# Kernel tuning notes

Measured on AMD Instinct MI355X. Metric: run time of the kernel, lower is better.

Reference implementation:

```python
import numpy as np
import jax
import jax.numpy as jnp
from jax import lax

D_MODEL = 1024
BATCH = 8
SEQ = 8192
DEPTH = 2
DEC_BATCH = 8
DEC_SEQ = 32
PAST_LEN = 4096

CHUNK = 64
Q_BLOCK = 128
N_EVEN = (DEPTH + 1) // 2
N_ODD = DEPTH // 2
RET_H = 4
RET_D = 128
RET_W = RET_H * RET_D
ROPE_BASE = 10000.0
FOX_H = 8
FOX_D = 64
FOX_W = FOX_H * FOX_D
AB_IN = 4 * RET_W + 3 * FOX_W + FOX_H
AB_OUT = RET_W + FOX_W
S5_GROUP = 16
S5_G = D_MODEL // S5_GROUP
S5_P = 64
DT_MIN = 1e-3
DT_MAX = 1e-1
MEM_LEN = 256
X_H = 4
X_D = D_MODEL // X_H
D_FF = 4 * D_MODEL
EPS = 1e-6
NEG_INF = -1e30
F32 = jnp.float32


def _rmsnorm(x, w):
    xf = x.astype(F32)
    y = xf * lax.rsqrt(jnp.mean(xf * xf, axis=-1, keepdims=True) + EPS)
    return y * w.astype(F32)


def _rotary(x, pos):
    half = x.shape[-1] // 2
    inv = ROPE_BASE ** (-jnp.arange(half, dtype=F32) / half)
    ang = pos.astype(F32)[:, None] * inv[None, :]
    cos = jnp.cos(ang)[None, :, None, :]
    sin = jnp.sin(ang)[None, :, None, :]
    xf = x.astype(F32)
    x1, x2 = xf[..., :half], xf[..., half:]
    return jnp.concatenate([x1 * cos - x2 * sin, x2 * cos + x1 * sin], axis=-1)


def _head_groupnorm(o, w):
    mu = jnp.mean(o, axis=-1, keepdims=True)
    var = jnp.mean(jnp.square(o - mu), axis=-1, keepdims=True)
    return (o - mu) * lax.rsqrt(var + EPS) * w.astype(F32)


def _retention(q, k, v, s0, chunk):
    B, T, H, d = q.shape
    n = T // chunk
    qc = q.reshape(B, n, chunk, H, d)
    kc = k.reshape(B, n, chunk, H, d)
    vc = v.reshape(B, n, chunk, H, d)
    lg = jnp.log(1.0 - 2.0 ** (-5.0 - jnp.arange(H, dtype=F32)))
    idx = jnp.arange(chunk, dtype=F32)
    dec_in = jnp.exp(lg[:, None, None] * jnp.abs(idx[:, None] - idx[None, :]))
    w_q = jnp.exp(lg[None, :] * (idx[:, None] + 1.0))
    w_k = jnp.exp(lg[None, :] * (chunk - 1.0 - idx[:, None]))
    scores = jnp.einsum('bnihd,bnjhd->bnhij', qc, kc) * dec_in
    intra = jnp.einsum('bnhij,bnjhe->bnihe', scores, vc)
    kv = jnp.einsum('bnjhd,bnjhe->nbhde', kc * w_k[:, :, None], vc)
    decay_chunk = jnp.exp(lg * chunk)[None, :, None, None]

    def step(s, kv_c):
        return s * decay_chunk + kv_c, s

    s_fin, s_before = lax.scan(step, s0, kv)
    inter = jnp.einsum('bnihd,nbhde->bnihe', qc * w_q[:, :, None], s_before)
    return (intra + inter).reshape(B, T, H, d), s_fin


def _fox_attend(q, k, v, cq, ck, qpos, kpos):
    s = jnp.einsum('bqhd,bkhd->bhqk', q, k).astype(F32) * (FOX_D ** -0.5)
    s = s + jnp.swapaxes(cq, 1, 2)[..., :, None] - jnp.swapaxes(ck, 1, 2)[..., None, :]
    s = jnp.where(kpos[None, :] <= qpos[:, None], s, NEG_INF)
    p = jax.nn.softmax(s, axis=-1)
    return jnp.einsum('bhqk,bkhd->bqhd', p.astype(v.dtype), v)


def _fox_prompt(q, k, v, logf):
    B, T, H, Dh = q.shape
    c = jnp.cumsum(logf, axis=1)
    kpos = jnp.arange(T)

    def block(i):
        start = i * Q_BLOCK
        qb = lax.dynamic_slice_in_dim(q, start, Q_BLOCK, axis=1)
        cb = lax.dynamic_slice_in_dim(c, start, Q_BLOCK, axis=1)
        return _fox_attend(qb, k, v, cb, c, start + jnp.arange(Q_BLOCK), kpos)

    out = lax.map(block, jnp.arange(T // Q_BLOCK))
    return jnp.moveaxis(out, 0, 1).reshape(B, T, H, Dh)


def _fox_sample(q, k, v, logf, k_past, v_past, logf_past):
    L = q.shape[1]
    P = k_past.shape[1]
    k_all = jnp.concatenate([k_past.astype(k.dtype), k], axis=1)
    v_all = jnp.concatenate([v_past.astype(v.dtype), v], axis=1)
    c = jnp.cumsum(jnp.concatenate([logf_past.astype(F32), logf], axis=1), axis=1)
    return _fox_attend(q, k_all, v_all, c[:, P:], c, P + jnp.arange(L), jnp.arange(P + L))


def _ab_mixer(h, pos, p, e, st):
    B, T, _ = h.shape
    z = h @ p['w_in_ab'][e]
    splits = [RET_W, 2 * RET_W, 3 * RET_W, 4 * RET_W,
              4 * RET_W + FOX_W, 4 * RET_W + 2 * FOX_W, 4 * RET_W + 3 * FOX_W]
    rq, rk, rv, rg, fq, fk, fv, fl = jnp.split(z, splits, axis=-1)
    rq = _rotary(rq.reshape(B, T, RET_H, RET_D), pos)
    rk = _rotary(rk.reshape(B, T, RET_H, RET_D), pos) * (RET_D ** -0.5)
    rv = rv.reshape(B, T, RET_H, RET_D).astype(F32)
    if st is None:
        s0 = jnp.zeros((B, RET_H, RET_D, RET_D), F32)
        blk = CHUNK
    else:
        s0 = st['ret'][e].astype(F32)
        blk = T
    ro, s_new = _retention(rq, rk, rv, s0, blk)
    ro = _head_groupnorm(ro, p['ret_gn_w'][e]).reshape(B, T, RET_W) * jax.nn.silu(rg.astype(F32))
    fq = fq.reshape(B, T, FOX_H, FOX_D)
    fk = fk.reshape(B, T, FOX_H, FOX_D)
    fv = fv.reshape(B, T, FOX_H, FOX_D)
    logf = jax.nn.log_sigmoid(fl.astype(F32) + p['b_fox_f'][e].astype(F32))
    if st is None:
        fo = _fox_prompt(fq, fk, fv, logf)
    else:
        fo = _fox_sample(fq, fk, fv, logf, st['fox_k'][e], st['fox_v'][e], st['fox_logf'][e])
    mixed = jnp.concatenate([ro.astype(h.dtype), fo.reshape(B, T, FOX_W).astype(h.dtype)], axis=-1)
    return mixed @ p['w_out_ab'][e], (s_new, fk, fv, logf)


def _s5_discretize(lam_re, lam_im, log_dt, b_re, b_im):
    lam_re = lam_re.astype(F32)
    lam_im = lam_im.astype(F32)
    dt = jnp.exp(log_dt.astype(F32))[:, None]
    mag = jnp.exp(lam_re * dt)
    a_re = mag * jnp.cos(lam_im * dt)
    a_im = mag * jnp.sin(lam_im * dt)
    den = lam_re * lam_re + lam_im * lam_im
    num_re = a_re - 1.0
    f_re = (num_re * lam_re + a_im * lam_im) / den
    f_im = (a_im * lam_re - num_re * lam_im) / den
    b_re = b_re.astype(F32)
    b_im = b_im.astype(F32)
    bb_re = f_re[..., None] * b_re - f_im[..., None] * b_im
    bb_im = f_re[..., None] * b_im + f_im[..., None] * b_re
    return a_re, a_im, bb_re, bb_im


def _s5_combine(e1, e2):
    a1r, a1i, b1r, b1i = e1
    a2r, a2i, b2r, b2i = e2
    return (a2r * a1r - a2i * a1i, a2r * a1i + a2i * a1r,
            a2r * b1r - a2i * b1i + b2r, a2r * b1i + a2i * b1r + b2i)


def _s5_mixer(h, p, o, st):
    B, T, _ = h.shape
    u = (h @ p['w_in_c'][o]).astype(F32).reshape(B, T, S5_G, S5_GROUP)
    a_re, a_im, bb_re, bb_im = _s5_discretize(p['s5_lambda_re'][o], p['s5_lambda_im'][o],
                                              p['s5_log_dt'][o], p['s5_b_re'][o], p['s5_b_im'][o])
    bu_re = jnp.einsum('gpc,btgc->btgp', bb_re, u)
    bu_im = jnp.einsum('gpc,btgc->btgp', bb_im, u)
    if st is not None:
        x0_re = st['s5_re'][o].astype(F32)
        x0_im = st['s5_im'][o].astype(F32)
        bu_re = bu_re.at[:, 0].add(a_re * x0_re - a_im * x0_im)
        bu_im = bu_im.at[:, 0].add(a_re * x0_im + a_im * x0_re)
    A_re = jnp.broadcast_to(a_re, bu_re.shape)
    A_im = jnp.broadcast_to(a_im, bu_im.shape)
    _, _, xr, xi = lax.associative_scan(_s5_combine, (A_re, A_im, bu_re, bu_im), axis=1)
    c_re = p['s5_c_re'][o].astype(F32)
    c_im = p['s5_c_im'][o].astype(F32)
    y = (jnp.einsum('gcp,btgp->btgc', c_re, xr) - jnp.einsum('gcp,btgp->btgc', c_im, xi)
         + p['s5_d'][o].astype(F32) * u)
    y = y.reshape(B, T, D_MODEL).astype(h.dtype)
    g = y @ p['w_glu'][o]
    out = g[..., :D_MODEL] * jax.nn.sigmoid(g[..., D_MODEL:])
    return out, (xr[:, -1], xi[:, -1])


def _memory_kv(mem, norm_w, w_k, w_v):
    B, M, _ = mem.shape
    m = _rmsnorm(mem, norm_w).astype(mem.dtype)
    return (m @ w_k).reshape(B, M, X_H, X_D), (m @ w_v).reshape(B, M, X_H, X_D)


def _cross_attn(h, mk, mv, w_q, w_o):
    B, T, _ = h.shape
    q = (h @ w_q).reshape(B, T, X_H, X_D)
    s = jnp.einsum('bthd,bmhd->bhtm', q, mk.astype(q.dtype)).astype(F32) * (X_D ** -0.5)
    pr = jax.nn.softmax(s, axis=-1)
    o = jnp.einsum('bhtm,bmhd->bthd', pr.astype(h.dtype), mv.astype(h.dtype))
    return o.reshape(B, T, D_MODEL) @ w_o


def _sq_relu_mlp(h, w_up, w_down):
    return jnp.square(jax.nn.relu(h @ w_up)) @ w_down


def _run_group(x, pos, p, mem=None, st=None):
    dt = x.dtype
    new = {'ret': [], 'fox_k': [], 'fox_v': [], 'fox_logf': [], 's5_re': [], 's5_im': [],
           'mem_k': [], 'mem_v': []}
    for layer in range(DEPTH):
        g = p['norm_w'][layer]
        h = _rmsnorm(x, g[0]).astype(dt)
        if layer % 2 == 0:
            mix, (s_ret, fk, fv, flf) = _ab_mixer(h, pos, p, layer // 2, st)
            new['ret'].append(s_ret)
            new['fox_k'].append(fk)
            new['fox_v'].append(fv)
            new['fox_logf'].append(flf)
        else:
            mix, (sr, si) = _s5_mixer(h, p, layer // 2, st)
            new['s5_re'].append(sr)
            new['s5_im'].append(si)
        x = x + _rmsnorm(mix, g[1]).astype(dt)
        h = _rmsnorm(x, g[2]).astype(dt)
        if st is None:
            mk, mv = _memory_kv(mem, p['mem_norm_w'][layer], p['w_xk'][layer], p['w_xv'][layer])
            new['mem_k'].append(mk)
            new['mem_v'].append(mv)
        else:
            mk, mv = st['mem_k'][layer], st['mem_v'][layer]
        x = x + _rmsnorm(_cross_attn(h, mk, mv, p['w_xq'][layer], p['w_xo'][layer]), g[3]).astype(dt)
        h = _rmsnorm(x, g[4]).astype(dt)
        x = x + _rmsnorm(_sq_relu_mlp(h, p['w_up'][layer], p['w_down'][layer]), g[5]).astype(dt)
    return x, new


def setup_inputs(seed: int = 0) -> dict:
    key = jax.random.key(seed)
    ks = jax.random.split(key, 40)
# ... rest of the reference not shown
```

## Files before the change

kernel.hip:

```cpp
#include <hip/hip_runtime.h>
#include <hip/hip_cooperative_groups.h>
#include <cstdio>
#include <cstdint>
namespace cg = cooperative_groups;
namespace pg8 {
#define PG8_LAS __attribute__((address_space(3)))
typedef unsigned short bf16_t;
typedef short bf16x8 __attribute__((ext_vector_type(8)));
typedef float f32x4 __attribute__((ext_vector_type(4)));
typedef unsigned u32x4 __attribute__((ext_vector_type(4)));
constexpr int BM = 256, BK = 64, HALF = 128, HTB = HALF * BK * 2  , STAGE_BYTES = 8 * HTB, NXCD = 8, WGM = 8;

__host__ __device__ __forceinline__ int lds_byte(int r, int c) { const int st = (r >> 4) * 2 + (c >> 5), rr = r & 15, cc = c & 31, ob = rr * 64 + cc * 2; return st * 1024 + (ob ^ (((ob >> 9) & 1) << 5)); }
__host__ __device__ __forceinline__ void stage_rc(int b, int& R, int& C) { const int st = b / 1024, sb = b % 1024, swz = sb ^ (((sb >> 9) & 1) << 5); R = (st >> 1) * 16 + swz / 64; C = (st & 1) * 32 + (swz % 64) / 2; }
__host__ __device__ __forceinline__ int perm32(int rho) { const int n = rho >> 4, i = rho & 15; return 8 * (i >> 2) + 4 * n + (i & 3); }

struct Unit { int pm, pn; };
struct Gemm { const bf16_t* A; const bf16_t* Bt; int M, N, K; };

struct StaticOrder {
    int nM, nN, nwg, G, c;
    __host__ __device__ void init(int M, int N, int G_, int c_) { nM = M / BM; nN = N / BM; nwg = nM * nN; G = G_; c = c_; }
    __host__ __device__ bool next(int i, Unit& u) const {
        const long L = (long)i * G + c; if (L >= nwg) return false;
// ... 74 lines not shown
            PG8_LDB(B0, 1, 0); PG8_LDB(B1, 1, 1); PG8_SCHED; PG8_LDA(At, 1, 0); PG8_STAGE(PG8_SA(0, 1), a2 + hstep, voffA);
            PG8_WAIT_V(8); PG8_WAIT_L(0); PG8_BAR; PG8_MMA(0, 0, At, B0); PG8_MMA(0, 1, At, B1); PG8_BAR; PG8_SCHED;
            PG8_LDA(At, 1, 1); PG8_STAGE(PG8_SB(1, 0), b3, voffB); PG8_STAGE(PG8_SB(1, 1), b3 + hstep, voffB); PG8_STAGE(PG8_SA(1, 0), a3, voffA);
            PG8_WAIT_V(8); PG8_WAIT_L(0); PG8_BAR; PG8_MMA(1, 0, At, B0); PG8_MMA(1, 1, At, B1); PG8_BAR; PG8_SCHED;
            } else {
            PG8_LDB(B0, 0, 0); PG8_SCHED; PG8_LDA(At, 0, 0); PG8_STAGE(PG8_SA(1, 1), a1 + hstep, voffA);
            PG8_WAIT_L(8); PG8_BAR; PG8_WAIT_L(0); PG8_MMA(0, 0, At, B0); PG8_BAR; PG8_SCHED;
            PG8_LDB(B1, 0, 1); PG8_STAGE(PG8_SB(0, 0), b2, voffB);
            PG8_BAR; PG8_WAIT_L(0); PG8_MMA(0, 1, At, B1); PG8_BAR;
            PG8_LDA(At, 0, 1); PG8_STAGE(PG8_SA(0, 0), a2, voffA);
            PG8_BAR; PG8_WAIT_L(0); PG8_MMA(1, 0, At, B0); PG8_BAR; PG8_SCHED;
            PG8_STAGE(PG8_SB(0, 1), b2 + hstep, voffB);
            PG8_WAIT_V(6); PG8_BAR; PG8_MMA(1, 1, At, B1); PG8_BAR;
            PG8_LDB(B0, 1, 0); PG8_SCHED; PG8_LDA(At, 1, 0); PG8_STAGE(PG8_SA(0, 1), a2 + hstep, voffA);
            PG8_WAIT_L(8); PG8_BAR; PG8_WAIT_L(0); PG8_MMA(0, 0, At, B0); PG8_BAR; PG8_SCHED;
            PG8_LDB(B1, 1, 1); PG8_STAGE(PG8_SB(1, 0), b3, voffB);
            PG8_BAR; PG8_WAIT_L(0); PG8_MMA(0, 1, At, B1); PG8_BAR;
            PG8_LDA(At, 1, 1); PG8_STAGE(PG8_SA(1, 0), a3, voffA);
            PG8_BAR; PG8_WAIT_L(0); PG8_MMA(1, 0, At, B0); PG8_BAR; PG8_SCHED;
            PG8_STAGE(PG8_SB(1, 1), b3 + hstep, voffB);
            PG8_WAIT_V(6); PG8_BAR; PG8_MMA(1, 1, At, B1); PG8_BAR;
            }
        }
        if constexpr (ALIGN_EPI) { if (wr == 0) PG8_BAR; }
        if constexpr (!Epi::AFTER_DRAIN) { E(acc, cur, wr, wc, fr, fq); S.done(cur); }
        if (!has_next) break;
#pragma unroll
        for (int a = 0; a < 2; ++a)
#pragma unroll
            for (int b = 0; b < 2; ++b)
#pragma unroll
                for (int m = 0; m < 4; ++m)
#pragma unroll
                    for (int n = 0; n < 2; ++n) acc[a][b][m][n] = (f32x4){0.f, 0.f, 0.f, 0.f};
        cur = nxt; cA = nA; cB = nB; ++ui;
        if constexpr (ALIGN_EPI) { if (wr == 1) PG8_BAR; }
    }
    PG8_WAIT_V(0);
    if constexpr (!ALIGN_EPI) { if (wr == 0) PG8_BAR; }
    PG8_BAR;
    if constexpr (Epi::AFTER_DRAIN) { E.fused(acc, cur, wr, wc, fr, fq, lds, wid, lane); S.done(cur); }
#undef PG8_SA
#undef PG8_SB
#undef PG8_STAGE
#undef PG8_LDA
#undef PG8_LDB
#undef PG8_MMA
#undef PG8_WAIT_V
#undef PG8_WAIT_L
#undef PG8_BAR
#undef PG8_SCHED
}
}

#define LAS __attribute__((address_space(3)))
typedef unsigned short bf16_t;
typedef short bf16x8 __attribute__((ext_vector_type(8)));
typedef short s16x4 __attribute__((ext_vector_type(4)));
typedef float f32x4 __attribute__((ext_vector_type(4)));
typedef float f32x2 __attribute__((ext_vector_type(2)));
typedef float f32x16 __attribute__((ext_vector_type(16)));
typedef unsigned u32x4 __attribute__((ext_vector_type(4)));
typedef unsigned u32x2 __attribute__((ext_vector_type(2)));
typedef __bf16 bf16x2_t __attribute__((ext_vector_type(2)));
using pg8::Unit;

__device__ __forceinline__ unsigned pk2(float lo, float hi) { f32x2 v = {lo, hi}; bf16x2_t b = __builtin_convertvector(v, bf16x2_t); return __builtin_bit_cast(unsigned, b); }
__device__ __forceinline__ float bflo(unsigned w) { return __uint_as_float(w << 16); }
__device__ __forceinline__ float bfhi(unsigned w) { return __uint_as_float(w & 0xffff0000u); }
__device__ __forceinline__ bf16_t f2bf(float f) { return (bf16_t)(pk2(f, 0.f) & 0xffffu); }
__device__ __forceinline__ float ex2(float x) { return __builtin_amdgcn_exp2f(x); }
__device__ __forceinline__ float wave_sum(float v) {
#pragma unroll
    for (int o = 1; o < 64; o <<= 1) v += __shfl_xor(v, o);
    return v;
}
#define LDSBAR() asm volatile("s_waitcnt lgkmcnt(0)" ::: "memory")
#define MFMA32(a, b, c) __builtin_amdgcn_mfma_f32_32x32x16_bf16((a), (b), (c), 0, 0, 0)
#define MFMA16(a, b, c) __builtin_amdgcn_mfma_f32_16x16x32_bf16((a), (b), (c), 0, 0, 0)

constexpr int DM = 1024, RP = 65536, RS = 256, R = RP + RS, T = 8192, TS = 32, PAST = 4096, TKS = PAST + TS;
constexpr float LOG2E = 1.4426950408889634f;
constexpr float EPS = 1e-6f;
constexpr size_t O_Y = 0, O_RSP = (size_t)R * 1024, O_RSS = O_RSP + 524288, O_FKP = O_RSS + 524288, O_FVP = O_FKP + (size_t)RP * 512,
                 O_LFP = O_FVP + (size_t)RP * 512, O_FKS = O_LFP + (size_t)RP * 8, O_FVS = O_FKS + 131072, O_LFS = O_FVS + 131072,
                 O_S5RP = O_LFS + 2048, O_S5IP = O_S5RP + 32768, O_S5RS = O_S5IP + 32768, O_S5IS = O_S5RS + 32768, O_MK = O_S5IS + 32768,
                 O_MV = O_MK + 4194304, O_END = O_MV + 4194304;
constexpr size_t MiB = 1u << 20;
constexpr size_t WS_W = 1 * MiB, WS_ROPE = 65 * MiB, WS_C2P = 69 * MiB, WS_C2S = 71 * MiB, WS_MEMN = 73 * MiB, WS_MEMK = 81 * MiB, WS_MEMVT = 97 * MiB,
                 WS_S5T = 113 * MiB, WS_LE = 114 * MiB, WS_KVS = 118 * MiB, WS_A = 120 * MiB, WS_B = 249 * MiB, WS_C = 763 * MiB, WS_FKS = 892 * MiB,
                 WS_FVTS = 925 * MiB, WS_END = 960 * MiB;
constexpr size_t W_AB = 0, W_OUT = W_AB + 3840 * 1024, W_INC = W_OUT + 1048576, W_GLU = W_INC + 1048576, W_XQ = W_GLU + 2097152, W_XKV = W_XQ + 2097152,
                 W_XO = W_XKV + 4194304, W_UP = W_XO + 2097152, W_DN = W_UP + 8388608, W_ENDE = W_DN + 8388608;
static_assert(W_ENDE * 2 <= 64 * MiB, "weights region");
constexpr size_t B_RQ = 0, B_RK = (size_t)R * 512, B_RG = 2 * (size_t)R * 512, B_FQ = 3 * (size_t)R * 512, B_FK = 4 * (size_t)R * 512, B_KT = 5 * (size_t)R * 512,
                 B_VT = B_KT + (size_t)RP * 512, B_FVT = B_VT + (size_t)RP * 512, B_KTS = B_FVT + (size_t)RP * 512, B_VTS = B_KTS + 131072, B_ENDE = B_VTS + 131072;
static_assert(B_ENDE * 2 <= 514 * MiB, "region B");
constexpr size_t B_X2 = 129 * MiB / 2;
constexpr int LDS_BYTES = 139264;

struct Params {
    const float* in[33];
    float* out;
    unsigned char* ws;
};

// ... 162 lines not shown
                                p[0] = f2bf(v.x); p[TKS] = f2bf(v.y); p[2 * TKS] = f2bf(v.z); p[3 * TKS] = f2bf(v.w);
                            }
                        } else {
                            if (sec < 8) {
                                const f32x4 bb = *(const f32x4*)(bfox + sec);
                                f32x4 o; o.x = logsig(v.x + bb.x); o.y = logsig(v.y + bb.y); o.z = logsig(v.z + bb.z); o.w = logsig(v.w + bb.w);
                                if (!samp) *(f32x4*)(out + O_LFP + (size_t)row * 8 + sec) = o;
                                else *(f32x4*)(out + O_LFS + (size_t)rr * 8 + sec) = o;
                            }
                        }
                    }
                asm volatile("" ::: "memory");
            }
    }
};

__device__ __forceinline__ void wtrans(const float* __restrict__ src, int K, int Ns, bf16_t* dst, int Nd, int mode, int gtid, int gsz) {
    const int items = Nd * (K >> 3);
    for (int it = gtid; it < items; it += gsz) {
        const int n = it % Nd, k0 = (it / Nd) << 3;
        int col = n; bool z = false;
        if (mode == 1) { if (n < 1024) { const int w = n & 127; col = (n & ~127) + (w >> 1) + 64 * (w & 1); } else if (n >= 3592) z = true; }
        else if (mode == 2) { col = ((n >> 7) & 1) * 1024 + (n >> 8) * 128 + (n & 127); }
        const float* s = src + (size_t)k0 * Ns + (z ? 0 : col);
        float v0 = s[0], v1 = s[(size_t)Ns], v2 = s[2 * (size_t)Ns], v3 = s[3 * (size_t)Ns], v4 = s[4 * (size_t)Ns], v5 = s[5 * (size_t)Ns], v6 = s[6 * (size_t)Ns], v7 = s[7 * (size_t)Ns];
        u32x4 o; o.x = pk2(v0, v1); o.y = pk2(v2, v3); o.z = pk2(v4, v5); o.w = pk2(v6, v7);
        if (z) o = (u32x4){0u, 0u, 0u, 0u};
        *(u32x4*)(dst + (size_t)n * K + k0) = o;
    }
}
__device__ __forceinline__ void ttrans(const float* __restrict__ src, int rows, int C, bf16_t* dst, size_t dpitch, int gtid, int gsz) {
    const int items = C * (rows >> 3);
    for (int it = gtid; it < items; it += gsz) {
        const int c = it % C, r0 = (it / C) << 3;
        const float* s = src + (size_t)r0 * C + c;
        float v0 = s[0], v1 = s[(size_t)C], v2 = s[2 * (size_t)C], v3 = s[3 * (size_t)C], v4 = s[4 * (size_t)C], v5 = s[5 * (size_t)C], v6 = s[6 * (size_t)C], v7 = s[7 * (size_t)C];
        u32x4 o; o.x = pk2(v0, v1); o.y = pk2(v2, v3); o.z = pk2(v4, v5); o.w = pk2(v6, v7);
        *(u32x4*)(dst + (size_t)c * dpitch + r0) = o;
    }
}
__device__ __forceinline__ void cvt8(const float* __restrict__ s, bf16_t* d) {
    const f32x4 a = *(const f32x4*)s, b = *(const f32x4*)(s + 4);
    u32x4 o; o.x = pk2(a.x, a.y); o.y = pk2(a.z, a.w); o.z = pk2(b.x, b.y); o.w = pk2(b.z, b.w);
    *(u32x4*)d = o;
}
__device__ __forceinline__ void norm_row(const float* xr, const float* g, bf16_t* orow, int lane) {
    f32x4 v[4]; float s = 0.f;
#pragma unroll
    for (int j = 0; j < 4; ++j) { v[j] = ((const f32x4*)xr)[lane + 64 * j]; s += (v[j].x * v[j].x + v[j].y * v[j].y) + (v[j].z * v[j].z + v[j].w * v[j].w); }
    const float rstd = rsqrtf(wave_sum(s) * (1.f / 1024.f) + EPS);
#pragma unroll
    for (int j = 0; j < 4; ++j) { const f32x4 gg = ((const f32x4*)g)[lane + 64 * j]; const f32x4 o = v[j] * rstd * gg; u32x2 w; w.x = pk2(o.x, o.y); w.y = pk2(o.z, o.w); ((u32x2*)orow)[lane + 64 * j] = w; }
}
__device__ __forceinline__ void resnorm_phase(const bf16_t* mix, const float* xp, const float* xs, const float* ga, const float* gb, float* xout, bf16_t* h, int gw, int ngw, int lane) {
    for (int row = gw; row < R; row += ngw) {
        const float* xr = row < RP ? xp + (size_t)row * 1024 : xs + (size_t)(row - RP) * 1024;
        f32x4 xv[4], mv[4]; float s = 0.f;
#pragma unroll
        for (int j = 0; j < 4; ++j) {
            xv[j] = ((const f32x4*)xr)[lane + 64 * j];
            const u32x2 w = ((const u32x2*)(mix + (size_t)row * 1024))[lane + 64 * j];
            mv[j] = (f32x4){bflo(w.x), bfhi(w.x), bflo(w.y), bfhi(w.y)};
            s += (mv[j].x * mv[j].x + mv[j].y * mv[j].y) + (mv[j].z * mv[j].z + mv[j].w * mv[j].w);
        }
        const float rm = rsqrtf(wave_sum(s) * (1.f / 1024.f) + EPS);
        float s2 = 0.f;
#pragma unroll
        for (int j = 0; j < 4; ++j) {
            const f32x4 gg = ((const f32x4*)ga)[lane + 64 * j];
            xv[j] = xv[j] + mv[j] * rm * gg;
            ((f32x4*)(xout + (size_t)row * 1024))[lane + 64 * j] = xv[j];
            s2 += (xv[j].x * xv[j].x + xv[j].y * xv[j].y) + (xv[j].z * xv[j].z + xv[j].w * xv[j].w);
        }
        if (gb) {
            const float rx = rsqrtf(wave_sum(s2) * (1.f / 1024.f) + EPS);
#pragma unroll
            for (int j = 0; j < 4; ++j) { const f32x4 gg = ((const f32x4*)gb)[lane + 64 * j]; const f32x4 o = xv[j] * rx * gg; u32x2 w; w.x = pk2(o.x, o.y); w.y = pk2(o.z, o.w); ((u32x2*)(h + (size_t)row * 1024))[lane + 64 * j] = w; }
        }
    }
}

__device__ __forceinline__ float ret_lg2(int h) { return __log2f(1.f - ex2((float)(-5 - h))); }
__device__ __forceinline__ void ret_passA(const Params& P, int wid, int lane) {
    bf16_t* B = (bf16_t*)(P.ws + WS_B);
    bf16_t* KV = (bf16_t*)(P.ws + WS_C);
    bf16_t* KVS = (bf16_t*)(P.ws + WS_KVS);
    const int l32 = lane & 31, hh = lane >> 5;
    const int mt = wid >> 1, nt0 = (wid & 1) * 2;
    for (int u = blockIdx.x; u < 4096 + 32; u += gridDim.x) {
        const bool samp = u >= 4096;
        f32x16 d0 = {}, d1 = {};
        if (!samp) {
            const bf16_t* vt = B + B_VT + (size_t)u * 8192; const bf16_t* kt = B + B_KT + (size_t)u * 8192;
#pragma unroll
            for (int ks = 0; ks < 4; ++ks) {
                const bf16x8 a = *(const bf16x8*)(vt + (32 * mt + l32) * 64 + 16 * ks + 8 * hh);
                const bf16x8 b0 = *(const bf16x8*)(kt + (32 * nt0 + l32) * 64 + 16 * ks + 8 * hh);
                const bf16x8 b1 = *(const bf16x8*)(kt + (32 * nt0 + 32 + l32) * 64 + 16 * ks + 8 * hh);
                d0 = MFMA32(a, b0, d0); d1 = MFMA32(a, b1, d1);
            }
            bf16_t* o = KV + (size_t)u * 16384;
#pragma unroll
            for (int r = 0; r < 16; ++r) { const int e = 32 * mt + (r & 3) + 8 * (r >> 2) + 4 * hh; o[e * 128 + 32 * nt0 + l32] = f2bf(d0[r]); o[e * 128 + 32 * nt0 + 32 + l32] = f2bf(d1[r]); }
        } else {
            const int bh = u - 4096, hd = bh & 3;
            const bf16_t* vt = B + B_VTS + (size_t)bh * 4096; const bf16_t* kt = B + B_KTS + (size_t)bh * 4096;
#pragma unroll
            for (int ks = 0; ks < 2; ++ks) {
                const bf16x8 a = *(const bf16x8*)(vt + (32 * mt + l32) * 32 + 16 * ks + 8 * hh);
                const bf16x8 b0 = *(const bf16x8*)(kt + (32 * nt0 + l32) * 32 + 16 * ks + 8 * hh);
                const bf16x8 b1 = *(const bf16x8*)(kt + (32 * nt0 + 32 + l32) * 32 + 16 * ks + 8 * hh);
                d0 = MFMA32(a, b0, d0); d1 = MFMA32(a, b1, d1);
            }
            const float g32 = ex2(ret_lg2(hd) * 32.f);
            const float* s0 = P.in[2] + (size_t)bh * 16384; float* so = P.out + O_RSS + (size_t)bh * 16384; bf16_t* sb = KVS + (size_t)bh * 16384;
#pragma unroll
            for (int r = 0; r < 16; ++r) {
                const int e = 32 * mt + (r & 3) + 8 * (r >> 2) + 4 * hh;
#pragma unroll
                for (int q = 0; q < 2; ++q) {
                    const int dp = 32 * nt0 + 32 * q + l32, d = (dp >> 1) + 64 * (dp & 1);
                    const float s = s0[d * 128 + e];
                    so[d * 128 + e] = s * g32 + (q ? d1[r] : d0[r]);
                    sb[e * 128 + dp] = f2bf(s);
                }
            }
        }
    }
}
__device__ __forceinline__ void ret_passB(const Params& P, int tid) {
    unsigned* KV = (unsigned*)(P.ws + WS_C);
// ... 362 lines not shown
        for (int i = gtid; i < 4096; i += gsz) {
            const int g = i >> 6, p = i & 63;
            const double lr = P.in[17][i], li = P.in[18][i], dt = exp((double)P.in[19][g]);
            const double mag = exp(lr * dt), ar = mag * cos(li * dt), ai = mag * sin(li * dt);
            S5A[i] = (f32x2){(float)ar, (float)ai};
            const double magL = exp(lr * dt * S5_LSEG);
            S5AL[i] = (f32x2){(float)(magL * cos(li * dt * S5_LSEG)), (float)(magL * sin(li * dt * S5_LSEG))};
            const double den = lr * lr + li * li, nre = ar - 1.0;
            const double fr = (nre * lr + ai * li) / den, fi = (ai * lr - nre * li) / den;
            const float* br = P.in[20] + (size_t)i * 16; const float* bi = P.in[21] + (size_t)i * 16;
#pragma unroll
            for (int part = 0; part < 2; ++part)
#pragma unroll
                for (int h2 = 0; h2 < 2; ++h2) {
                    float v[8];
#pragma unroll
                    for (int k = 0; k < 8; ++k) { const int c = 8 * h2 + k; v[k] = part == 0 ? (float)(fr * br[c] - fi * bi[c]) : (float)(fr * bi[c] + fi * br[c]); }
                    u32x4 o; o.x = pk2(v[0], v[1]); o.y = pk2(v[2], v[3]); o.z = pk2(v[4], v[5]); o.w = pk2(v[6], v[7]);
                    const int kb = 2 * part + (p >> 5), ln = (p & 31) + 32 * h2;
                    *(u32x4*)(SB5 + ((size_t)(g * 4 + kb) * 64 + ln) * 8) = o;
                }
        }
        for (int i = gtid; i < 64 * 4 * 64; i += gsz) {
            const int ln = i & 63, ks = (i >> 6) & 3, g = i >> 8;
            const int c = ln & 15;
            float v[8];
#pragma unroll
            for (int k = 0; k < 8; ++k) { const int kidx = 32 * ks + 8 * (ln >> 4) + k, p = kidx >> 1; v[k] = (kidx & 1) ? -P.in[23][((size_t)g * 16 + c) * 64 + p] : P.in[22][((size_t)g * 16 + c) * 64 + p]; }
            u32x4 o; o.x = pk2(v[0], v[1]); o.y = pk2(v[2], v[3]); o.z = pk2(v[4], v[5]); o.w = pk2(v[6], v[7]);
            *(u32x4*)(SC5 + (size_t)i * 8) = o;
        }
    }
    {
        bf16_t* FKS = (bf16_t*)(P.ws + WS_FKS); bf16_t* FVTS = (bf16_t*)(P.ws + WS_FVTS);
        for (int i = gtid; i < 8 * PAST * 64; i += gsz) { const int b = i / (PAST * 64), r = i % (PAST * 64); cvt8(P.in[3] + (size_t)i * 8, FKS + (size_t)b * TKS * 512 + (size_t)r * 8); }
        for (int b = 0; b < 8; ++b) ttrans(P.in[4] + (size_t)b * PAST * 512, PAST, 512, FVTS + (size_t)b * 512 * TKS, TKS, gtid, gsz);
        bf16_t* MK = (bf16_t*)(P.ws + WS_MEMK); bf16_t* MVT = (bf16_t*)(P.ws + WS_MEMVT);
        for (int i = gtid; i < 2 * 8 * 32768; i += gsz) { const int lb = i >> 15, r = i & 32767, l = lb >> 3, b = lb & 7; cvt8(P.in[8] + (size_t)i * 8, MK + (size_t)(l * 16 + 8 + b) * 262144 + (size_t)r * 8); }
        for (int lb = 0; lb < 16; ++lb) { const int l = lb >> 3, b = lb & 7; ttrans(P.in[9] + (size_t)lb * 262144, 256, 1024, MVT + (size_t)(l * 16 + 8 + b) * 262144, 256, gtid, gsz); }
    }
    {
        bf16_t* H = (bf16_t*)(P.ws + WS_A); bf16_t* MEMN = (bf16_t*)(P.ws + WS_MEMN);
        for (int row = gw; row < R + 4096; row += ngw) {
            if (row < R) { const float* xr = row < RP ? P.in[0] + (size_t)row * 1024 : P.in[1] + (size_t)(row - RP) * 1024; norm_row(xr, P.in[11], H + (size_t)row * 1024, lane); }
            else { const int q = row - R, l = q >> 11, r = q & 2047; norm_row(P.in[10] + (size_t)r * 1024, P.in[26] + l * 1024, MEMN + (size_t)q * 1024, lane); }
        }
    }
}
__device__ __forceinline__ void cumsum_task(const Params& P, int q, int lane) {
    const bool samp = q >= 64; const int bh = q & 63, b = bh >> 3, hd = bh & 7;
    const int n = samp ? TKS : T;
    float* dst = samp ? (float*)(P.ws + WS_C2S) + (size_t)bh * TKS : (float*)(P.ws + WS_C2P) + (size_t)bh * T;
    float carry = 0.f;
    for (int base = 0; base < n; base += 64) {
        const int idx = base + lane; float v = 0.f;
        if (idx < n) {
            if (!samp) v = P.out[O_LFP + ((size_t)b * T + idx) * 8 + hd];
            else v = idx < PAST ? P.in[5][((size_t)b * PAST + idx) * 8 + hd] : P.out[O_LFS + ((size_t)b * 32 + idx - PAST) * 8 + hd];
        }
#pragma unroll
        for (int o = 1; o < 64; o <<= 1) { const float t = __shfl_up(v, o); if (lane >= o) v += t; }
        if (idx < n) dst[idx] = (carry + v) * LOG2E;
        carry += __shfl(v, 63);
    }
}

template <class Epi> __device__ __forceinline__ void run_gemm(LAS unsigned char* lds, const bf16_t* A, const bf16_t* Bt, int M, int N, int K, const Epi& E) {
    pg8::Gemm g{A, Bt, M, N, K}; pg8::StaticOrder S; S.init(M, N, (int)gridDim.x, (int)blockIdx.x);
    pg8::gemm_phase<Epi, pg8::StaticOrder, true, true>(lds, g, S, E);
}

#define PHASE_BEGIN if (ph >= ph_lo && ph < ph_hi) { int tid = threadIdx.x; asm volatile("" : "+v"(tid)); const int lane = tid & 63, wid = __builtin_amdgcn_readfirstlane(tid >> 6); const int gw = blockIdx.x * 8 + wid, ngw = gridDim.x * 8; (void)lane; (void)gw; (void)ngw;
#define PHASE_END   if (ph + 1 < ph_hi) grid.sync(); } ++ph;
template <int layer> __device__ __forceinline__ void layer_phases(const Params& P, LAS unsigned char* lds, cg::grid_group& grid, int& ph, int ph_lo, int ph_hi, bf16_t* W, bf16_t* A, bf16_t* B, bf16_t* C, float* xo, float* xo_s) {
        const float* nw = P.in[11] + layer * 6144;
        if constexpr (layer == 1) {
            PHASE_BEGIN { EpiPlain<0> E{B, 1024, 1.f}; run_gemm(lds, A, W + W_INC, R, 1024, 1024, E); } PHASE_END
            PHASE_BEGIN s5_phase(P, lds, 1, wid, lane); PHASE_END
            PHASE_BEGIN s5_phase(P, lds, 2, wid, lane); PHASE_END
            PHASE_BEGIN { EpiGlu E{C}; run_gemm(lds, B + B_X2, W + W_GLU, R, 2048, 1024, E); } PHASE_END
            PHASE_BEGIN resnorm_phase(C, xo, xo_s, nw + 1024, nw + 2048, xo, A, gw, ngw, lane); PHASE_END
        }
        PHASE_BEGIN { EpiPlain<0> E{B, 1024, 0.0625f * LOG2E}; run_gemm(lds, A, W + W_XQ + (size_t)layer * 1048576, R, 1024, 1024, E); } PHASE_END
        PHASE_BEGIN xattn_phase(P, lds, layer, tid, wid, lane); PHASE_END
        PHASE_BEGIN { EpiPlain<0> E{C, 1024, 1.f}; run_gemm(lds, B + B_X2, W + W_XO + (size_t)layer * 1048576, R, 1024, 1024, E); } PHASE_END
        PHASE_BEGIN resnorm_phase(C, xo, xo_s, nw + 3072, nw + 4096, xo, A, gw, ngw, lane); PHASE_END
        PHASE_BEGIN { EpiPlain<1> E{B, 4096, 1.f}; run_gemm(lds, A, W + W_UP + (size_t)layer * 4194304, R, 4096, 1024, E); } PHASE_END
        PHASE_BEGIN { EpiPlain<0> E{C, 1024, 1.f}; run_gemm(lds, B, W + W_DN + (size_t)layer * 4194304, R, 1024, 4096, E); } PHASE_END
        PHASE_BEGIN resnorm_phase(C, xo, xo_s, nw + 5120, layer == 0 ? nw + 6144 : nullptr, xo, A, gw, ngw, lane); PHASE_END
    }
__global__ void __launch_bounds__(512) mega_fwd(Params P, int ph_lo, int ph_hi) {
    extern __shared__ __attribute__((aligned(16))) unsigned char lds_raw[];
    LAS unsigned char* lds = (LAS unsigned char*)lds_raw;
    cg::grid_group grid = cg::this_grid();
    bf16_t* W = (bf16_t*)(P.ws + WS_W);
    bf16_t* A = (bf16_t*)(P.ws + WS_A);
    bf16_t* B = (bf16_t*)(P.ws + WS_B);
    bf16_t* C = (bf16_t*)(P.ws + WS_C);
    float* xo = P.out; float* xo_s = P.out + (size_t)RP * 1024;
    int ph = 0;

    PHASE_BEGIN prologue(P, tid, wid, lane); PHASE_END
    PHASE_BEGIN {
        EpiAB E{B, (bf16_t*)(P.ws + WS_FKS), (bf16_t*)(P.ws + WS_FVTS), P.out, (const float*)(P.ws + WS_ROPE), P.in[13]};
        run_gemm(lds, A, W + W_AB, R, 3840, 1024, E);
        for (int l = 0; l < 2; ++l) {
            EpiMemKV E2{P.out + O_MK, P.out + O_MV, (bf16_t*)(P.ws + WS_MEMK), (bf16_t*)(P.ws + WS_MEMVT), l};
            run_gemm(lds, (const bf16_t*)(P.ws + WS_MEMN) + (size_t)l * 2048 * 1024, W + W_XKV + (size_t)l * 2097152, 2048, 2048, 1024, E2);
        }
    } PHASE_END
    PHASE_BEGIN { ret_passA(P, wid, lane); if (blockIdx.x < 16) cumsum_task(P, blockIdx.x * 8 + wid, lane); } PHASE_END
    PHASE_BEGIN ret_passB(P, tid); PHASE_END
    PHASE_BEGIN {
        LAS float* red = (LAS float*)lds;
        for (int u = blockIdx.x; u < 4096 + 32; u += gridDim.x) { if (u < 4096) ret_unitC<64>(P, red, u >> 7, u & 127, wid, lane); else ret_unitC<32>(P, red, u - 4096, 0, wid, lane); }
        __syncthreads();
        fox_phase(P, lds, tid, wid, lane);
    } PHASE_END
    PHASE_BEGIN { EpiPlain<0> E{C, 1024, 1.f}; run_gemm(lds, A, W + W_OUT, R, 1024, 1024, E); } PHASE_END
    PHASE_BEGIN resnorm_phase(C, P.in[0], P.in[1], P.in[11] + 1024, P.in[11] + 2048, xo, A, gw, ngw, lane); PHASE_END
    layer_phases<0>(P, lds, grid, ph, ph_lo, ph_hi, W, A, B, C, xo, xo_s);
    layer_phases<1>(P, lds, grid, ph, ph_lo, ph_hi, W, A, B, C, xo, xo_s);
}

extern "C" void kernel_launch(void* const* d_in, const int* in_sizes, int n_in, void* d_out, int out_size, void* d_ws, size_t ws_size, hipStream_t stream) {
    static int grid = 0;
    if (grid == 0) {
        if (n_in != 33 || (size_t)out_size != O_END || ws_size < WS_END) { fprintf(stderr, "kernel_launch: unexpected shapes n_in %d out %d ws %zu\n", n_in, out_size, ws_size); grid = -1; return; }
        int dev = 0, cus = 0, per_cu = 0;
        hipGetDevice(&dev);
        hipDeviceGetAttribute(&cus, hipDeviceAttributeMultiprocessorCount, dev);
        if (hipFuncSetAttribute((const void*)mega_fwd, hipFuncAttributeMaxDynamicSharedMemorySize, LDS_BYTES) != hipSuccess) { fprintf(stderr, "kernel_launch: hipFuncSetAttribute failed\n"); grid = -1; return; }
        if (hipOccupancyMaxActiveBlocksPerMultiprocessor(&per_cu, (const void*)mega_fwd, 512, LDS_BYTES) != hipSuccess || per_cu < 1) { fprintf(stderr, "kernel_launch: occupancy query %d\n", per_cu); per_cu = 1; (void)hipGetLastError(); }
        grid = cus * per_cu;
    }
    if (grid < 0) return;
    Params p{};
    for (int i = 0; i < 33; ++i) p.in[i] = (const float*)d_in[i];
    p.out = (float*)d_out; p.ws = (unsigned char*)d_ws;
    int lo = 0, hi = 1000;
    void* args[] = {&p, &lo, &hi};
    hipError_t e = hipLaunchCooperativeKernel((const void*)mega_fwd, dim3(grid), dim3(512), args, LDS_BYTES, stream);
    if (e != hipSuccess) fprintf(stderr, "cooperative launch failed: %s (grid %d)\n", hipGetErrorString(e), grid);
}
```

Before: 7.640 ms.

## Replace grid.sync with hierarchical XCD barrier and software-pipeline resnorm rows

Swaps the cooperative grid.sync between phases, after the first one, for a custom two-level barrier: blocks count per XCD, then one leader per XCD meets at a top-level counter. Timeout and spin caps guard against hangs. The residual-norm phase now handles two rows at a time with nontemporal loads prefetched one iteration ahead, and the cumsum task batches eight 64-element loads before its scans. It also adds REP_* repetition macros for profiling, which default to one, and an unused gbar helper. The hand-written barrier brings correctness and memory-ordering risk, including its state words living at a fixed workspace offset.

```diff
diff --git a/kernel.hip b/kernel.hip
--- a/kernel.hip
+++ b/kernel.hip
@@ -150,6 +150,21 @@
 #undef PG8_SCHED
 }
 }
+#ifndef REP_FOX
+#define REP_FOX 1
+#endif
+#ifndef REP_PRO
+#define REP_PRO 1
+#endif
+#ifndef REP_RET
+#define REP_RET 1
+#endif
+#ifndef REP_XA
+#define REP_XA 1
+#endif
+#ifndef REP_S5
+#define REP_S5 1
+#endif
 
 #define LAS __attribute__((address_space(3)))
 typedef unsigned short bf16_t;
@@ -418,31 +433,47 @@
 #pragma unroll
     for (int j = 0; j < 4; ++j) { const f32x4 gg = ((const f32x4*)g)[lane + 64 * j]; const f32x4 o = v[j] * rstd * gg; u32x2 w; w.x = pk2(o.x, o.y); w.y = pk2(o.z, o.w); ((u32x2*)orow)[lane + 64 * j] = w; }
 }
+struct RnRow { f32x4 x[4]; u32x2 m[4]; };
+__device__ __forceinline__ void rn_load(RnRow& r, const bf16_t* mix, const float* xp, const float* xs, int row, int lane) {
+    const float* xr = row < RP ? xp + (size_t)row * 1024 : xs + (size_t)(row - RP) * 1024;
+#pragma unroll
+    for (int j = 0; j < 4; ++j) { r.x[j] = __builtin_nontemporal_load((const f32x4*)xr + lane + 64 * j); r.m[j] = __builtin_nontemporal_load((const u32x2*)(mix + (size_t)row * 1024) + lane + 64 * j); }
+}
+__device__ __forceinline__ void rn_proc(const RnRow& r, const float* ga, const float* gb, float* xout, bf16_t* h, int row, int lane) {
+    f32x4 xv[4], mv[4]; float s = 0.f;
+#pragma unroll
+    for (int j = 0; j < 4; ++j) {
+        const u32x2 w = r.m[j];
+        mv[j] = (f32x4){bflo(w.x), bfhi(w.x), bflo(w.y), bfhi(w.y)};
+        s += (mv[j].x * mv[j].x + mv[j].y * mv[j].y) + (mv[j].z * mv[j].z + mv[j].w * mv[j].w);
+    }
+    const float rm = rsqrtf(wave_sum(s) * (1.f / 1024.f) + EPS);
+    float s2 = 0.f;
+#pragma unroll
+    for (int j = 0; j < 4; ++j) {
+        const f32x4 gg = ((const f32x4*)ga)[lane + 64 * j];
+        xv[j] = r.x[j] + mv[j] * rm * gg;
+        ((f32x4*)(xout + (size_t)row * 1024))[lane + 64 * j] = xv[j];
+        s2 += (xv[j].x * xv[j].x + xv[j].y * xv[j].y) + (xv[j].z * xv[j].z + xv[j].w * xv[j].w);
+    }
+    if (gb) {
+        const float rx = rsqrtf(wave_sum(s2) * (1.f / 1024.f) + EPS);
+#pragma unroll
+        for (int j = 0; j < 4; ++j) { const f32x4 gg = ((const f32x4*)gb)[lane + 64 * j]; const f32x4 o = xv[j] * rx * gg; u32x2 w; w.x = pk2(o.x, o.y); w.y = pk2(o.z, o.w); ((u32x2*)(h + (size_t)row * 1024))[lane + 64 * j] = w; }
+    }
+}
 __device__ __forceinline__ void resnorm_phase(const bf16_t* mix, const float* xp, const float* xs, const float* ga, const float* gb, float* xout, bf16_t* h, int gw, int ngw, int lane) {
-    for (int row = gw; row < R; row += ngw) {
-        const float* xr = row < RP ? xp + (size_t)row * 1024 : xs + (size_t)(row - RP) * 1024;
-        f32x4 xv[4], mv[4]; float s = 0.f;
-#pragma unroll
-        for (int j = 0; j < 4; ++j) {
-            xv[j] = ((const f32x4*)xr)[lane + 64 * j];
-            const u32x2 w = ((const u32x2*)(mix + (size_t)row * 1024))[lane + 64 * j];
-            mv[j] = (f32x4){bflo(w.x), bfhi(w.x), bflo(w.y), bfhi(w.y)};
-            s += (mv[j].x * mv[j].x + mv[j].y * mv[j].y) + (mv[j].z * mv[j].z + mv[j].w * mv[j].w);
-        }
-        const float rm = rsqrtf(wave_sum(s) * (1.f / 1024.f) + EPS);
-        float s2 = 0.f;
-#pragma unroll
-        for (int j = 0; j < 4; ++j) {
-            const f32x4 gg = ((const f32x4*)ga)[lane + 64 * j];
-            xv[j] = xv[j] + mv[j] * rm * gg;
-            ((f32x4*)(xout + (size_t)row * 1024))[lane + 64 * j] = xv[j];
-            s2 += (xv[j].x * xv[j].x + xv[j].y * xv[j].y) + (xv[j].z * xv[j].z + xv[j].w * xv[j].w);
-        }
-        if (gb) {
-            const float rx = rsqrtf(wave_sum(s2) * (1.f / 1024.f) + EPS);
-#pragma unroll
-            for (int j = 0; j < 4; ++j) { const f32x4 gg = ((const f32x4*)gb)[lane + 64 * j]; const f32x4 o = xv[j] * rx * gg; u32x2 w; w.x = pk2(o.x, o.y); w.y = pk2(o.z, o.w); ((u32x2*)(h + (size_t)row * 1024))[lane + 64 * j] = w; }
-        }
+    int row = gw * 2;
+    if (row >= R) return;
+    RnRow a0, a1, b0, b1;
+    rn_load(a0, mix, xp, xs, row, lane); rn_load(a1, mix, xp, xs, row + 1, lane);
+    for (;;) {
+        const int nrow = row + ngw * 2;
+        const bool more = nrow < R;
+        if (more) { rn_load(b0, mix, xp, xs, nrow, lane); rn_load(b1, mix, xp, xs, nrow + 1, lane); }
+        rn_proc(a0, ga, gb, xout, h, row, lane); rn_proc(a1, ga, gb, xout, h, row + 1, lane);
+        if (!more) break;
+        a0 = b0; a1 = b1; row = nrow;
     }
 }
 
@@ -911,37 +942,134 @@
     const int n = samp ? TKS : T;
     float* dst = samp ? (float*)(P.ws + WS_C2S) + (size_t)bh * TKS : (float*)(P.ws + WS_C2P) + (size_t)bh * T;
     float carry = 0.f;
-    for (int base = 0; base < n; base += 64) {
-        const int idx = base + lane; float v = 0.f;
-        if (idx < n) {
-            if (!samp) v = P.out[O_LFP + ((size_t)b * T + idx) * 8 + hd];
-            else v = idx < PAST ? P.in[5][((size_t)b * PAST + idx) * 8 + hd] : P.out[O_LFS + ((size_t)b * 32 + idx - PAST) * 8 + hd];
-        }
-#pragma unroll
-        for (int o = 1; o < 64; o <<= 1) { const float t = __shfl_up(v, o); if (lane >= o) v += t; }
-        if (idx < n) dst[idx] = (carry + v) * LOG2E;
-        carry += __shfl(v, 63);
+    for (int base0 = 0; base0 < n; base0 += 512) {
+        float vv[8];
+#pragma unroll
+        for (int k = 0; k < 8; ++k) {
+            const int idx = base0 + 64 * k + lane; float v = 0.f;
+            if (idx < n) {
+                if (!samp) v = P.out[O_LFP + ((size_t)b * T + idx) * 8 + hd];
+                else v = idx < PAST ? P.in[5][((size_t)b * PAST + idx) * 8 + hd] : P.out[O_LFS + ((size_t)b * 32 + idx - PAST) * 8 + hd];
+            }
+            vv[k] = v;
+        }
+#pragma unroll
+        for (int k = 0; k < 8; ++k) {
+            const int idx = base0 + 64 * k + lane; float v = vv[k];
+#pragma unroll
+            for (int o = 1; o < 64; o <<= 1) { const float t = __shfl_up(v, o); if (lane >= o) v += t; }
+            if (idx < n) dst[idx] = (carry + v) * LOG2E;
+            carry += __shfl(v, 63);
+        }
     }
 }
 
 template <class Epi> __device__ __forceinline__ void run_gemm(LAS unsigned char* lds, const bf16_t* A, const bf16_t* Bt, int M, int N, int K, const Epi& E) {
     pg8::Gemm g{A, Bt, M, N, K}; pg8::StaticOrder S; S.init(M, N, (int)gridDim.x, (int)blockIdx.x);
+#ifndef GEMM_REP
+#define GEMM_REP 1
+#endif
+#pragma unroll 1
+    for (int rep_ = 0; rep_ < GEMM_REP; ++rep_)
     pg8::gemm_phase<Epi, pg8::StaticOrder, true, true>(lds, g, S, E);
 }
 
+#define XB_TMO      128
+#define XB_XCNT(j)  (256  + 64 * (j))
+#define XB_XSUB(j)  (1280 + 64 * (j))
+#define XB_XGEN(j)  (2304 + 64 * (j))
+#define XB_TOP      3328
+#define XB_TOPGEN   3392
+#define XCD_BAR_WORDS 3456
+#define XB_SPIN_CAP (1u << 18)
+
+__device__ __forceinline__ unsigned xb_ld(unsigned* p)              { return __hip_atomic_load(p, __ATOMIC_RELAXED, __HIP_MEMORY_SCOPE_AGENT); }
+__device__ __forceinline__ unsigned xb_add(unsigned* p, unsigned v) { return __hip_atomic_fetch_add(p, v, __ATOMIC_RELAXED, __HIP_MEMORY_SCOPE_AGENT); }
+__device__ __forceinline__ unsigned xb_xcc_id() { return (unsigned)__builtin_amdgcn_s_getreg((3 << 11) | 20) & 0xFu; }
+#define XB_SPIN(cond, bar) do { unsigned _sp = 0; while (cond) { __builtin_amdgcn_s_sleep(1); \
+    if ((++_sp & 255u) == 0u) { if (xb_ld(&(bar)[XB_TMO])) break; if (_sp > XB_SPIN_CAP) { atomicAdd(&(bar)[XB_TMO], 1u); break; } } } } while (0)
+
+struct XcdBarrier {
+    unsigned* bar; unsigned x;
+    volatile LAS unsigned* st;
+};
+
+__device__ __forceinline__ XcdBarrier xcd_barrier_post(unsigned* bar, volatile LAS unsigned* st) {
+    XcdBarrier b; b.bar = bar; b.x = xb_xcc_id(); b.st = st;
+    if (threadIdx.x == 0) (void)xb_add(&bar[XB_XCNT(b.x)], 1u);
+    return b;
+}
+__device__ __forceinline__ void xcd_barrier_complete(unsigned* bar, unsigned x, unsigned& nloc, unsigned& nx) {
+    const unsigned G = gridDim.x * gridDim.y * gridDim.z;
+    unsigned sum, cnt, mine, sp = 0u;
+    for (;;) {
+        sum = 0u; cnt = 0u; mine = 0u;
+#pragma unroll
+        for (unsigned j = 0; j < 16; ++j) { const unsigned c = xb_ld(&bar[XB_XCNT(j)]); sum += c; cnt += (c > 0u) ? 1u : 0u; mine = (j == x) ? c : mine; }
+        if (sum == G) break;
+        __builtin_amdgcn_s_sleep(1);
+        if ((++sp & 255u) == 0u) { if (xb_ld(&bar[XB_TMO])) break; if (sp > XB_SPIN_CAP) { atomicAdd(&bar[XB_TMO], 1u); break; } }
+    }
+    nloc = mine > 0u ? mine : 1u; nx = cnt > 0u ? cnt : 1u;
+}
+
+__device__ __forceinline__ void xcd_barrier(const XcdBarrier& b) {
+    asm volatile("s_waitcnt vmcnt(0)" ::: "memory");
+    __syncthreads();
+    if (threadIdx.x == 0) {
+        unsigned* bar = b.bar;
+        __builtin_amdgcn_s_waitcnt(0);
+        unsigned nloc = b.st[0], nx = b.st[1];
+        if (nloc == 0u) { xcd_barrier_complete(bar, b.x, nloc, nx); b.st[0] = nloc; b.st[1] = nx; }
+        const unsigned old = xb_add(&bar[XB_XSUB(b.x)], 1u);
+        const unsigned gen = old / nloc;
+        if (old + 1u == (gen + 1u) * nloc) {
+            __builtin_amdgcn_fence(__ATOMIC_RELEASE, "agent");
+            asm volatile("s_waitcnt vmcnt(0)" ::: "memory");
+            const unsigned og = xb_add(&bar[XB_TOP], 1u);
+            const unsigned tg = og / nx;
+            if (og + 1u == (tg + 1u) * nx) xb_add(&bar[XB_TOPGEN], 1u);
+            else XB_SPIN(xb_ld(&bar[XB_TOPGEN]) == tg, bar);
+            __builtin_amdgcn_fence(__ATOMIC_ACQUIRE, "agent");
+            xb_add(&bar[XB_XGEN(b.x)], 1u);
+            asm volatile("s_waitcnt vmcnt(0)" ::: "memory");
+        } else {
+            XB_SPIN(xb_ld(&bar[XB_XGEN(b.x)]) == gen, bar);
+            __builtin_amdgcn_fence(__ATOMIC_ACQUIRE, "agent");
+            asm volatile("s_waitcnt vmcnt(0)" ::: "memory");
+        }
+    }
+    __syncthreads();
+}
+
+__device__ __forceinline__ void gbar(unsigned* ctr, int& gen) {
+    asm volatile("s_waitcnt vmcnt(0) lgkmcnt(0)" ::: "memory");
+    __syncthreads();
+    if (threadIdx.x == 0) {
+        __builtin_amdgcn_fence(__ATOMIC_RELEASE, "agent");
+        asm volatile("s_waitcnt vmcnt(0)" ::: "memory");
+        const unsigned target = (unsigned)(gen + 1) * gridDim.x;
+        __hip_atomic_fetch_add(ctr, 1u, __ATOMIC_RELAXED, __HIP_MEMORY_SCOPE_AGENT);
+        while (__hip_atomic_load(ctr, __ATOMIC_RELAXED, __HIP_MEMORY_SCOPE_AGENT) < target) __builtin_amdgcn_s_sleep(2);
+        __builtin_amdgcn_fence(__ATOMIC_ACQUIRE, "agent");
+        asm volatile("s_waitcnt vmcnt(0)" ::: "memory");
+    }
+    __syncthreads();
+    ++gen;
+}
 #define PHASE_BEGIN if (ph >= ph_lo && ph < ph_hi) { int tid = threadIdx.x; asm volatile("" : "+v"(tid)); const int lane = tid & 63, wid = __builtin_amdgcn_readfirstlane(tid >> 6); const int gw = blockIdx.x * 8 + wid, ngw = gridDim.x * 8; (void)lane; (void)gw; (void)ngw;
-#define PHASE_END   if (ph + 1 < ph_hi) grid.sync(); } ++ph;
-template <int layer> __device__ __forceinline__ void layer_phases(const Params& P, LAS unsigned char* lds, cg::grid_group& grid, int& ph, int ph_lo, int ph_hi, bf16_t* W, bf16_t* A, bf16_t* B, bf16_t* C, float* xo, float* xo_s) {
+#define PHASE_END   if (ph + 1 < ph_hi) { if (ph == 0) { grid.sync(); if (threadIdx.x == 0) (void)xb_add(&xbar.bar[XB_XCNT(xbar.x)], 1u); } else xcd_barrier(xbar); } } ++ph;
+template <int layer> __device__ __forceinline__ void layer_phases(const Params& P, LAS unsigned char* lds, cg::grid_group& grid, int& ph, const XcdBarrier& xbar, int ph_lo, int ph_hi, bf16_t* W, bf16_t* A, bf16_t* B, bf16_t* C, float* xo, float* xo_s) {
         const float* nw = P.in[11] + layer * 6144;
         if constexpr (layer == 1) {
             PHASE_BEGIN { EpiPlain<0> E{B, 1024, 1.f}; run_gemm(lds, A, W + W_INC, R, 1024, 1024, E); } PHASE_END
-            PHASE_BEGIN s5_phase(P, lds, 1, wid, lane); PHASE_END
-            PHASE_BEGIN s5_phase(P, lds, 2, wid, lane); PHASE_END
+            PHASE_BEGIN for (int rp_ = 0; rp_ < REP_S5; ++rp_) s5_phase(P, lds, 1, wid, lane); PHASE_END
+            PHASE_BEGIN for (int rp_ = 0; rp_ < REP_S5; ++rp_) s5_phase(P, lds, 2, wid, lane); PHASE_END
             PHASE_BEGIN { EpiGlu E{C}; run_gemm(lds, B + B_X2, W + W_GLU, R, 2048, 1024, E); } PHASE_END
             PHASE_BEGIN resnorm_phase(C, xo, xo_s, nw + 1024, nw + 2048, xo, A, gw, ngw, lane); PHASE_END
         }
         PHASE_BEGIN { EpiPlain<0> E{B, 1024, 0.0625f * LOG2E}; run_gemm(lds, A, W + W_XQ + (size_t)layer * 1048576, R, 1024, 1024, E); } PHASE_END
-        PHASE_BEGIN xattn_phase(P, lds, layer, tid, wid, lane); PHASE_END
+        PHASE_BEGIN for (int rp_ = 0; rp_ < REP_XA; ++rp_) xattn_phase(P, lds, layer, tid, wid, lane); PHASE_END
         PHASE_BEGIN { EpiPlain<0> E{C, 1024, 1.f}; run_gemm(lds, B + B_X2, W + W_XO + (size_t)layer * 1048576, R, 1024, 1024, E); } PHASE_END
         PHASE_BEGIN resnorm_phase(C, xo, xo_s, nw + 3072, nw + 4096, xo, A, gw, ngw, lane); PHASE_END
         PHASE_BEGIN { EpiPlain<1> E{B, 4096, 1.f}; run_gemm(lds, A, W + W_UP + (size_t)layer * 4194304, R, 4096, 1024, E); } PHASE_END
@@ -958,8 +1086,14 @@
     bf16_t* C = (bf16_t*)(P.ws + WS_C);
     float* xo = P.out; float* xo_s = P.out + (size_t)RP * 1024;
     int ph = 0;
-
-    PHASE_BEGIN prologue(P, tid, wid, lane); PHASE_END
+    unsigned* barw = (unsigned*)(P.ws + 4096);
+    if (blockIdx.x == 0) for (int i = threadIdx.x; i < XCD_BAR_WORDS; i += 512) __hip_atomic_store(barw + i, 0u, __ATOMIC_RELAXED, __HIP_MEMORY_SCOPE_AGENT);
+    volatile LAS unsigned* bst = (volatile LAS unsigned*)(lds + LDS_BYTES - 64);
+    if (threadIdx.x == 0) { bst[0] = 0u; bst[1] = 0u; }
+    __syncthreads();
+    XcdBarrier xbar; xbar.bar = barw; xbar.x = xb_xcc_id(); xbar.st = bst;
+
+    PHASE_BEGIN for (int rp_ = 0; rp_ < REP_PRO; ++rp_) prologue(P, tid, wid, lane); PHASE_END
     PHASE_BEGIN {
         EpiAB E{B, (bf16_t*)(P.ws + WS_FKS), (bf16_t*)(P.ws + WS_FVTS), P.out, (const float*)(P.ws + WS_ROPE), P.in[13]};
         run_gemm(lds, A, W + W_AB, R, 3840, 1024, E);
@@ -968,18 +1102,19 @@
             run_gemm(lds, (const bf16_t*)(P.ws + WS_MEMN) + (size_t)l * 2048 * 1024, W + W_XKV + (size_t)l * 2097152, 2048, 2048, 1024, E2);
         }
     } PHASE_END
-    PHASE_BEGIN { ret_passA(P, wid, lane); if (blockIdx.x < 16) cumsum_task(P, blockIdx.x * 8 + wid, lane); } PHASE_END
+    PHASE_BEGIN { for (int rp_ = 0; rp_ < REP_RET; ++rp_) { ret_passA(P, wid, lane); if (blockIdx.x < 16) cumsum_task(P, blockIdx.x * 8 + wid, lane); } } PHASE_END
     PHASE_BEGIN ret_passB(P, tid); PHASE_END
     PHASE_BEGIN {
         LAS float* red = (LAS float*)lds;
+        for (int rp_ = 0; rp_ < REP_RET; ++rp_)
         for (int u = blockIdx.x; u < 4096 + 32; u += gridDim.x) { if (u < 4096) ret_unitC<64>(P, red, u >> 7, u & 127, wid, lane); else ret_unitC<32>(P, red, u - 4096, 0, wid, lane); }
         __syncthreads();
-        fox_phase(P, lds, tid, wid, lane);
+        for (int rp_ = 0; rp_ < REP_FOX; ++rp_) { fox_phase(P, lds, tid, wid, lane); __syncthreads(); }
     } PHASE_END
     PHASE_BEGIN { EpiPlain<0> E{C, 1024, 1.f}; run_gemm(lds, A, W + W_OUT, R, 1024, 1024, E); } PHASE_END
     PHASE_BEGIN resnorm_phase(C, P.in[0], P.in[1], P.in[11] + 1024, P.in[11] + 2048, xo, A, gw, ngw, lane); PHASE_END
-    layer_phases<0>(P, lds, grid, ph, ph_lo, ph_hi, W, A, B, C, xo, xo_s);
-    layer_phases<1>(P, lds, grid, ph, ph_lo, ph_hi, W, A, B, C, xo, xo_s);
+    layer_phases<0>(P, lds, grid, ph, xbar, ph_lo, ph_hi, W, A, B, C, xo, xo_s);
+    layer_phases<1>(P, lds, grid, ph, xbar, ph_lo, ph_hi, W, A, B, C, xo, xo_s);
 }
 
 extern "C" void kernel_launch(void* const* d_in, const int* in_sizes, int n_in, void* d_out, int out_size, void* d_ws, size_t ws_size, hipStream_t stream) {
```

New measurement: 7.250 ms. -5.1%, faster.
